# Kernel optimization log

Hardware: AMD Instinct MI355X
Metric: run time of the kernel (lower is better)

The kernel has to match this reference:

```python
import jax
import jax.numpy as jnp
from jax import lax

D_MODEL = 1024
BATCH = 4
SEQ = 4096
DEPTH = 2
DEC_BATCH = 128
DEC_SEQ = 1
PAST_LEN = 2048
PAGE_SIZE = 128

N_A_LAYERS = DEPTH // 2
N_B_LAYERS = DEPTH - N_A_LAYERS
POOL_WINDOWS = (2, 4, 8, 16)
N_POOL_GROUPS = len(POOL_WINDOWS)
POOL_GROUP_DIM = D_MODEL // N_POOL_GROUPS
POOL_BUF = max(POOL_WINDOWS) - 1
N_HEADS = 16
HEAD_DIM = D_MODEL // N_HEADS
N_KV_HEADS = 4
Q_PER_KV = N_HEADS // N_KV_HEADS
N_BRANCH = 3
CMP_BLOCK = 32
CMP_STRIDE = 16
CMP_HIDDEN = 2 * HEAD_DIM
SEL_BLOCK = 64
N_SELECT = 16
WINDOW = 512
D_FF = 4 * D_MODEL
Q_BLOCK = 64
RMS_EPS = 1e-6
FORCED_PRIORITY = 1e6


def _rmsnorm(x, g):
    xf = x.astype(jnp.float32)
    y = xf * lax.rsqrt(jnp.mean(xf * xf, axis=-1, keepdims=True) + RMS_EPS)
    return (y * g.astype(jnp.float32)).astype(x.dtype)


def _mlp_block(x, g, w_up, w_down):
    h = jnp.square(jax.nn.relu(_rmsnorm(x, g) @ w_up))
    return x + h @ w_down


def _alibi_slopes():
    return jnp.exp2(-8.0 * (jnp.arange(N_HEADS, dtype=jnp.float32) + 1.0) / N_HEADS)


def _pool_mix(u, w, scale):
    b, l, _ = u.shape
    uf = u.astype(jnp.float32).reshape(b, l, N_POOL_GROUPS, POOL_GROUP_DIM)
    cs = jnp.concatenate([jnp.zeros_like(uf[:, :1]), jnp.cumsum(uf, axis=1)], axis=1)
    t = jnp.arange(l)
    means = []
    for gi, win in enumerate(POOL_WINDOWS):
        lo = jnp.maximum(t + 1 - win, 0)
        cnt = jnp.minimum(t + 1, win).astype(jnp.float32)
        means.append((cs[:, 1:, gi] - cs[:, lo, gi]) / cnt[None, :, None])
    diff = (jnp.stack(means, axis=2) - uf).astype(u.dtype)
    y = jnp.einsum('blgc,gcd->blgd', diff, w).reshape(b, l, D_MODEL)
    return y * scale


def _pool_layer(x, past_rows, g, w, scale):
    u = _rmsnorm(x, g)
    t = x.shape[1]
    ucat = u if past_rows is None else jnp.concatenate([past_rows.astype(u.dtype), u], axis=1)
    y = _pool_mix(ucat, w, scale)[:, -t:]
    return x + y, ucat[:, -POOL_BUF:]


def _shared_kv(x, g, w_kv):
    b, t, _ = x.shape
    return (_rmsnorm(x, g) @ w_kv).reshape(b, t, N_BRANCH, 2, N_KV_HEADS, HEAD_DIM)


def _compress(rows, pe, w1, w2):
    b, l, g, d = rows.shape
    r = CMP_BLOCK // CMP_STRIDE
    n_sub = l // CMP_STRIDE
    n_cmp = n_sub - r + 1
    sub = rows[:, : n_sub * CMP_STRIDE].reshape(b, n_sub, CMP_STRIDE, g, d)
    blocks = jnp.concatenate([sub[:, k:k + n_cmp] for k in range(r)], axis=2)
    blocks = blocks + pe[None, None, :, None, :].astype(rows.dtype)
    flat = blocks.transpose(0, 1, 3, 2, 4).reshape(b, n_cmp, g, CMP_BLOCK * d)
    return jax.nn.silu(flat @ w1) @ w2


def _sel_blocks(rows):
    b, l, g, d = rows.shape
    n_sel = -(-l // SEL_BLOCK)
    rows = jnp.pad(rows, ((0, 0), (0, n_sel * SEL_BLOCK - l), (0, 0), (0, 0)))
    return rows.reshape(b, n_sel, SEL_BLOCK, g, d).transpose(0, 3, 1, 2, 4)


def _kv_summaries(rows, cmp_pe, cmp_w1, cmp_w2):
    kc = _compress(rows[:, :, 0, 0], cmp_pe[0], cmp_w1[0], cmp_w2[0])
    vc = _compress(rows[:, :, 0, 1], cmp_pe[1], cmp_w1[1], cmp_w2[1])
    ks = _sel_blocks(rows[:, :, 1, 0])
    vs = _sel_blocks(rows[:, :, 1, 1])
    return kc, vc, ks, vs


def _masked_softmax(s, mask):
    s = jnp.where(mask, s, -jnp.inf)
    m = jnp.max(s, axis=-1, keepdims=True)
    m = jnp.where(jnp.isfinite(m), m, 0.0)
    e = jnp.where(mask, jnp.exp(s - m), 0.0)
    return e / jnp.maximum(jnp.sum(e, axis=-1, keepdims=True), 1e-30)


def _query_side(x, g, w_qg, b_gate):
    b, t, _ = x.shape
    h = _rmsnorm(x, g) @ w_qg
    q = h[..., : N_HEADS * HEAD_DIM].reshape(b, t, N_HEADS, HEAD_DIM)
    gate = jax.nn.sigmoid((h[..., N_HEADS * HEAD_DIM:] + b_gate).astype(jnp.float32))
    return q, gate.reshape(b, t, N_HEADS, N_BRANCH)


def _nsa_attend(q, gate, pos_q, kc, vc, ks_blk, vs_blk, kw, vw, pos_w, slopes):
    b, c = q.shape[:2]
    n_cmp = kc.shape[1]
    n_sel = ks_blk.shape[2]
    dt = q.dtype
    f32 = jnp.float32
    qg = (q * HEAD_DIM ** -0.5).reshape(b, c, N_KV_HEADS, Q_PER_KV, HEAD_DIM)
    sl = slopes.reshape(N_KV_HEADS, Q_PER_KV)[None, None, :, :, None]
    tq = pos_q[:, None]

    cmp_end = jnp.arange(n_cmp) * CMP_STRIDE + (CMP_BLOCK - 1)
    dist_c = (tq - cmp_end[None, :]).astype(f32)
    s_c = jnp.einsum('bcgrd,bngd->bcgrn', qg, kc).astype(f32) - sl * dist_c[None, :, None, None, :]
    p_c = _masked_softmax(s_c, (dist_c >= 0)[None, :, None, None, :])
    o_c = jnp.einsum('bcgrn,bngd->bcgrd', p_c.astype(dt), vc)

    sub = jnp.arange(n_cmp)[:, None] + jnp.arange(CMP_BLOCK // CMP_STRIDE)[None, :]
    cmp_to_sel = jax.nn.one_hot(sub * CMP_STRIDE // SEL_BLOCK, n_sel, dtype=f32).sum(axis=1)
    imp = jnp.einsum('bcgrn,ns->bcgs', p_c, cmp_to_sel)
    blk = jnp.arange(n_sel)[None, :]
    cur = (pos_q // SEL_BLOCK)[:, None]
    forced = (blk == 0) | (blk == cur) | (blk == cur - 1)
    valid = blk * SEL_BLOCK <= tq
    pri = jnp.where(valid[None, :, None, :], jnp.where(forced[None, :, None, :], FORCED_PRIORITY, imp), -1.0)
    _, idx = lax.top_k(pri, min(N_SELECT, n_sel))
    n_k = idx.shape[-1]
    bi = jnp.arange(b)[:, None, None, None]
    gi = jnp.arange(N_KV_HEADS)[None, None, :, None]
    kb = ks_blk[bi, gi, idx]
    vb = vs_blk[bi, gi, idx]
    kpos = idx[..., None] * SEL_BLOCK + jnp.arange(SEL_BLOCK)
    dist_s = (pos_q[None, :, None, None, None] - kpos).astype(f32)[:, :, :, None]
    s_s = jnp.einsum('bcgrd,bcgkjd->bcgrkj', qg, kb).astype(f32) - sl[..., None] * dist_s
    p_s = _masked_softmax(s_s.reshape(b, c, N_KV_HEADS, Q_PER_KV, n_k * SEL_BLOCK),
                          (dist_s >= 0).reshape(b, c, N_KV_HEADS, 1, n_k * SEL_BLOCK))
    o_s = jnp.einsum('bcgrm,bcgmd->bcgrd', p_s.astype(dt),
                     vb.reshape(b, c, N_KV_HEADS, n_k * SEL_BLOCK, HEAD_DIM))

    dist_w = tq - pos_w[None, :]
    mask_w = (dist_w >= 0) & (dist_w < WINDOW) & (pos_w[None, :] >= 0)
    s_w = jnp.einsum('bcgrd,blgd->bcgrl', qg, kw).astype(f32) - sl * dist_w.astype(f32)[None, :, None, None, :]
    p_w = _masked_softmax(s_w, mask_w[None, :, None, None, :])
    o_w = jnp.einsum('bcgrl,blgd->bcgrd', p_w.astype(dt), vw)

    g = gate.reshape(b, c, N_KV_HEADS, Q_PER_KV, N_BRANCH)
    o = (g[..., 0:1] * o_c.astype(f32) + g[..., 1:2] * o_s.astype(f32) + g[..., 2:3] * o_w.astype(f32))
    return o.astype(dt).reshape(b, c, N_HEADS * HEAD_DIM)


def _nsa_prompt(q, gate, kc, vc, ks_blk, vs_blk, win_rows, slopes):
    b, t = q.shape[:2]
    n_chunks = t // Q_BLOCK
    win_pad = jnp.pad(win_rows, ((0, 0), (WINDOW, 0), (0, 0), (0, 0), (0, 0)))

    def chunk(args):
        ci, qc, gc = args
        c0 = ci * Q_BLOCK
        w = lax.dynamic_slice_in_dim(win_pad, c0, WINDOW + Q_BLOCK, axis=1)
        pos_q = c0 + jnp.arange(Q_BLOCK)
        pos_w = c0 - WINDOW + jnp.arange(WINDOW + Q_BLOCK)
        return _nsa_attend(qc, gc, pos_q, kc, vc, ks_blk, vs_blk, w[:, :, 0], w[:, :, 1], pos_w, slopes)

    qc = q.reshape(b, n_chunks, Q_BLOCK, N_HEADS, HEAD_DIM).swapaxes(0, 1)
    gc = gate.reshape(b, n_chunks, Q_BLOCK, N_HEADS, N_BRANCH).swapaxes(0, 1)
    out = lax.map(chunk, (jnp.arange(n_chunks, dtype=jnp.int32), qc, gc))
    return out.swapaxes(0, 1).reshape(b, t, N_HEADS * HEAD_DIM)


def setup_inputs(seed: int = 0) -> dict:
    key = jax.random.key(seed)
    ks = jax.random.split(key, 24)
    nrm = jax.random.normal
    f32 = jnp.float32
    n_pages = PAST_LEN // PAGE_SIZE
    n_used = DEC_BATCH * n_pages
    n_phys = n_used + n_used // 4
    win_buf = min(WINDOW, PAST_LEN)
    qg_out = N_HEADS * HEAD_DIM + N_BRANCH * N_HEADS
    kv_out = N_BRANCH * 2 * N_KV_HEADS * HEAD_DIM
    page_table = jax.random.permutation(ks[5], n_phys)[:n_used].astype(jnp.int32).reshape(DEC_BATCH, n_pages)
    return {
        'x_prompt': nrm(ks[0], (BATCH, SEQ, D_MODEL), f32),
        'x_sample': nrm(ks[1], (DEC_BATCH, DEC_SEQ, D_MODEL), f32),
        'state_pool': nrm(ks[2], (DEC_BATCH, N_A_LAYERS, POOL_BUF, D_MODEL), f32),
        'cache_kv_pages': nrm(ks[3], (n_phys, PAGE_SIZE, 2, 2, N_KV_HEADS, HEAD_DIM), f32),
        'state_win': nrm(ks[4], (DEC_BATCH, win_buf, 2, N_KV_HEADS, HEAD_DIM), f32),
        'page_table': page_table,
        'norm_mix': 1.0 + 0.02 * nrm(ks[6], (DEPTH, D_MODEL), f32),
        'norm_mlp': 1.0 + 0.02 * nrm(ks[7], (DEPTH, D_MODEL), f32),
        'w_up': nrm(ks[8], (DEPTH, D_MODEL, D_FF), f32) * D_MODEL ** -0.5,
        'w_down': nrm(ks[9], (DEPTH, D_FF, D_MODEL), f32) * D_FF ** -0.5,
        'pool_w': nrm(ks[10], (N_A_LAYERS, N_POOL_GROUPS, POOL_GROUP_DIM, POOL_GROUP_DIM), f32) * POOL_GROUP_DIM ** -0.5,
        'pool_scale': 1.0 + 0.02 * nrm(ks[11], (N_A_LAYERS, D_MODEL), f32),
        'norm_kv': 1.0 + 0.02 * nrm(ks[12], (D_MODEL,), f32),
        'w_kv': nrm(ks[13], (D_MODEL, kv_out), f32) * D_MODEL ** -0.5,
        'cmp_pe': 0.1 * nrm(ks[14], (2, CMP_BLOCK, HEAD_DIM), f32),
        'cmp_w1': nrm(ks[15], (2, CMP_BLOCK * HEAD_DIM, CMP_HIDDEN), f32) * (CMP_BLOCK * HEAD_DIM) ** -0.5,
        'cmp_w2': nrm(ks[16], (2, CMP_HIDDEN, HEAD_DIM), f32) * CMP_HIDDEN ** -0.5,
        'w_qg': nrm(ks[17], (N_B_LAYERS, D_MODEL, qg_out), f32) * D_MODEL ** -0.5,
        'b_gate': 0.01 * nrm(ks[18], (N_B_LAYERS, N_BRANCH * N_HEADS), f32),
        'w_o': nrm(ks[19], (N_B_LAYERS, N_HEADS * HEAD_DIM, D_MODEL), f32) * (N_HEADS * HEAD_DIM) ** -0.5,
        'norm_final': 1.0 + 0.02 * nrm(ks[20], (D_MODEL,), f32),
    }


def reference(x_prompt, x_sample, state_pool, cache_kv_pages, state_win, page_table,
              norm_mix, norm_mlp, w_up, w_down, pool_w, pool_scale, norm_kv, w_kv,
              cmp_pe, cmp_w1, cmp_w2, w_qg, b_gate, w_o, norm_final):
    slopes = _alibi_slopes()

    xp = x_prompt
    pool_p = []
    for layer in range(DEPTH):
        if layer < N_A_LAYERS:
            xp, rows = _pool_layer(xp, None, norm_mix[layer], pool_w[layer], pool_scale[layer])
            pool_p.append(rows)
        else:
            if layer == N_A_LAYERS:
                kv_p = _shared_kv(xp, norm_kv, w_kv)
                kv_rows_p = kv_p[:, :, :2]
                kc_p, vc_p, ks_p, vs_p = _kv_summaries(kv_rows_p, cmp_pe, cmp_w1, cmp_w2)
                win_rows_p = kv_p[:, :, 2]
                win_new_p = win_rows_p[:, -min(WINDOW, xp.shape[1]):]
            j = layer - N_A_LAYERS
# ... rest of the reference not shown
```

## Files before the change

kernel.hip:

```cpp
#include <hip/hip_runtime.h>
#include <hip/hip_bf16.h>
#include <cstdio>
#include <cstdint>
#include <cmath>

#ifndef MK_MULTI
#define MK_MULTI 0
#endif

constexpr int D = 1024, FF = 4096, SEQ = 4096, NB = 4, DB = 128, PAST = 2048;
constexpr int MP = NB * SEQ;
constexpr int MT = MP + DB;
constexpr int MPAD = 16640;
constexpr int NKVQG = 2816;
constexpr int CMP_ROWS_P = NB * 256 * 4;
constexpr int CMP_ROWS_S = DB * 128 * 4;
constexpr int CMP_ROWS = CMP_ROWS_P + CMP_ROWS_S;
constexpr float RMS_EPS = 1e-6f;
constexpr float LOG2E = 1.4426950408889634f;
constexpr float QSCALE = 0.125f * LOG2E;

namespace pg8 {
#define PG8_LAS __attribute__((address_space(3)))
typedef unsigned short bf16_t;
typedef short bf16x8 __attribute__((ext_vector_type(8)));
typedef float f32x4 __attribute__((ext_vector_type(4)));
typedef float f32x2 __attribute__((ext_vector_type(2)));
typedef unsigned u32x4 __attribute__((ext_vector_type(4)));
typedef unsigned u32x2 __attribute__((ext_vector_type(2)));
constexpr int BM = 256, BK = 64, HALF = 128, HTB = HALF * BK * 2, STAGE_BYTES = 8 * HTB, NXCD = 8, WGM = 8;

__host__ __device__ __forceinline__ int lds_byte(int r, int c) { const int st = (r >> 4) * 2 + (c >> 5), rr = r & 15, cc = c & 31, ob = rr * 64 + cc * 2; return st * 1024 + (ob ^ (((ob >> 9) & 1) << 5)); }
__host__ __device__ __forceinline__ void stage_rc(int b, int& R, int& C) { const int st = b / 1024, sb = b % 1024, swz = sb ^ (((sb >> 9) & 1) << 5); R = (st >> 1) * 16 + swz / 64; C = (st & 1) * 32 + (swz % 64) / 2; }
__host__ __device__ __forceinline__ int perm32(int rho) { const int n = rho >> 4, i = rho & 15; return 8 * (i >> 2) + 4 * n + (i & 3); }

struct Unit { int pm, pn; };
struct Gemm { const bf16_t* A; const bf16_t* Bt; int M, N, K, lda, ldb; size_t a_pn_off; };

struct StaticOrder {
    int nM, nN, nwg, G, c;
    __host__ __device__ void init(int M, int N, int G_, int c_) { nM = M / BM; nN = N / BM; nwg = nM * nN; G = G_; c = c_; }
    __host__ __device__ bool next(int i, Unit& u) const {
        const long L = (long)i * G + c; if (L >= nwg) return false;
        int wgid = (int)L; { const int q = nwg / NXCD, r = nwg % NXCD, xcd = wgid % NXCD, off = wgid / NXCD; wgid = (xcd < r ? xcd * (q + 1) : r * (q + 1) + (xcd - r) * q) + off; }
        const int nig = WGM * nN, gid = wgid / nig, fm = gid * WGM, gsz = (nM - fm) < WGM ? (nM - fm) : WGM;
        u.pm = fm + ((wgid % nig) % gsz); u.pn = (wgid % nig) / gsz; return true;
    }
    __device__ __forceinline__ void a_ready(const Unit&) const {}
    __device__ __forceinline__ void done(const Unit&) const {}
};

__device__ __forceinline__ unsigned cvt_pk_bf16(float lo, float hi) { unsigned r; asm volatile("v_cvt_pk_bf16_f32 %0, %1, %2" : "=v"(r) : "v"(lo), "v"(hi)); return r; }

__device__ __forceinline__ float row_rstd(const float* rs, int row) {
    const f32x4* p = (const f32x4*)(rs + (size_t)row * 16); const f32x4 a = p[0], b = p[1], c = p[2], d = p[3];
    const float s = ((a[0] + a[1]) + (a[2] + a[3])) + ((b[0] + b[1]) + (b[2] + b[3])) + ((c[0] + c[1]) + (c[2] + c[3])) + ((d[0] + d[1]) + (d[2] + d[3]));
    return 1.0f / sqrtf(s * (1.0f / 1024.0f) + RMS_EPS);
}

struct EpiResid {
    static constexpr bool PERM = false, AFTER_DRAIN = false;
    const float* base_p; const float* base_s;
    float* X; bf16_t* XB; float* RS; const float* scale;
    __device__ __forceinline__ void operator()(const f32x4 (&acc)[2][2][4][2], const Unit& u, int wr, int wc, int fr, int fq) const {
        const int col0 = u.pn * BM + wc * 32 + 4 * fq;
        f32x4 sc[2][2];
#pragma unroll
        for (int bj = 0; bj < 2; ++bj)
#pragma unroll
            for (int n = 0; n < 2; ++n) sc[bj][n] = scale ? *(const f32x4*)(scale + col0 + bj * HALF + n * 16) : (f32x4){1.f, 1.f, 1.f, 1.f};
#pragma unroll
        for (int ai = 0; ai < 2; ++ai) {
            if (u.pm * BM + ai * HALF >= MT) continue;
#pragma unroll
            for (int m = 0; m < 4; ++m) {
                const int row = u.pm * BM + ai * HALF + wr * 64 + m * 16 + fr;
                const float* bp = (row < MP) ? base_p + (size_t)row * D : base_s + (size_t)(row - MP) * D;
                float ss = 0.f;
#pragma unroll
                for (int bj = 0; bj < 2; ++bj)
#pragma unroll
                    for (int n = 0; n < 2; ++n) {
                        const int col = col0 + bj * HALF + n * 16;
                        const f32x4 v = *(const f32x4*)(bp + col) + acc[ai][bj][m][n] * sc[bj][n];
                        *(f32x4*)(X + (size_t)row * D + col) = v;
                        u32x2 w; w.x = cvt_pk_bf16(v[0], v[1]); w.y = cvt_pk_bf16(v[2], v[3]);
                        *(u32x2*)(XB + (size_t)row * D + col) = w;
                        ss += (v[0] * v[0] + v[1] * v[1]) + (v[2] * v[2] + v[3] * v[3]);
                    }
                ss += __shfl_xor(ss, 16); ss += __shfl_xor(ss, 32);
                if (fq == 0) RS[(size_t)row * 16 + u.pn * 4 + wc] = ss;
            }
        }
    }
};

struct EpiUp {
    static constexpr bool PERM = true, AFTER_DRAIN = false;
    bf16_t* H; const float* RS;
    __device__ __forceinline__ void operator()(const f32x4 (&acc)[2][2][4][2], const Unit& u, int wr, int wc, int fr, int fq) const {
        const int col0 = u.pn * BM + wc * 32 + 8 * fq;
#pragma unroll
        for (int ai = 0; ai < 2; ++ai) {
            if (u.pm * BM + ai * HALF >= MT) continue;
#pragma unroll
            for (int m = 0; m < 4; ++m) {
                const int row = u.pm * BM + ai * HALF + wr * 64 + m * 16 + fr;
                const float rstd = row_rstd(RS, row);
#pragma unroll
                for (int bj = 0; bj < 2; ++bj) {
                    f32x4 v0 = acc[ai][bj][m][0] * rstd, v1 = acc[ai][bj][m][1] * rstd;
#pragma unroll
                    for (int e = 0; e < 4; ++e) { const float a = fmaxf(v0[e], 0.f), b = fmaxf(v1[e], 0.f); v0[e] = a * a; v1[e] = b * b; }
                    u32x4 w; w.x = cvt_pk_bf16(v0[0], v0[1]); w.y = cvt_pk_bf16(v0[2], v0[3]); w.z = cvt_pk_bf16(v1[0], v1[1]); w.w = cvt_pk_bf16(v1[2], v1[3]);
                    *(u32x4*)(H + (size_t)row * FF + col0 + bj * HALF) = w;
                }
            }
        }
    }
};

struct EpiKvqg {
    static constexpr bool PERM = true, AFTER_DRAIN = false;
    const float* RS; const float* bgate;
    float* kv_p; float* kv_s; float* win_p; float* win_s;
    bf16_t* CMPA; bf16_t* KVS; bf16_t* KVW; bf16_t* Q; float* GATE;
    __device__ __forceinline__ void operator()(const f32x4 (&acc)[2][2][4][2], const Unit& u, int wr, int wc, int fr, int fq) const {
        const int pn = u.pn;
#pragma unroll
        for (int ai = 0; ai < 2; ++ai) {
            if (u.pm * BM + ai * HALF >= MT) continue;
#pragma unroll
            for (int m = 0; m < 4; ++m) {
                const int row = u.pm * BM + ai * HALF + wr * 64 + m * 16 + fr;
                const float rstd = row_rstd(RS, row);
                const bool prompt = row < MP; const int b = prompt ? (row >> 12) : (row - MP), t = row & (SEQ - 1);
#pragma unroll
                for (int bj = 0; bj < 2; ++bj) {
// ... 442 lines not shown
            SC_COMPUTE(1);
            if (tt + 2 < 16) SC_STORE(av0, wv0, 0);
            __syncthreads();
        }
#undef SC_COMPUTE
#undef SC_LOAD
#undef SC_STORE
        float* prow = P + (size_t)kv * CMP_ROWS * 256 + (size_t)(CMP_ROWS_P + (b * 128 + 32 * jb) * 4 + 32 * rb + r) * 256 + 128 * nh + 4 * h;
#pragma unroll
        for (int nt = 0; nt < 4; ++nt)
#pragma unroll
            for (int g4 = 0; g4 < 4; ++g4) *(f32x4*)(prow + 32 * nt + 8 * g4) = (f32x4){acc[nt][4 * g4], acc[nt][4 * g4 + 1], acc[nt][4 * g4 + 2], acc[nt][4 * g4 + 3]};
    }
}

constexpr int W2T_STR = 136;
__device__ __forceinline__ void p6_combine(Frame& F, int part, int cu, int ncu) {
    LAS bf16* W2T = (LAS bf16*)F.lds;
    LAS float* CBL = (LAS float*)(F.lds + 2 * 64 * W2T_STR * 2);
    const float* P = WSP(float, WS_CMPP); bf16* KC = WSP(bf16, WS_KC); float* KCS = WSP(float, WS_KCS);
    for (int i = F.tid; i < 2 * 128 * 64; i += 512) { const int kv = i >> 13, k = (i >> 6) & 127, d = i & 63; W2T[(kv * 64 + d) * W2T_STR + k] = (bf16)f2bf(F.cmp_w2[i]); }
    if (F.tid < 256) CBL[F.tid] = WSP(float, WS_CBIAS)[F.tid];
    __syncthreads();
    const int lane = F.lane, ml = lane & 15, fq = lane >> 4;
    const int gw = cu * NWAVES + F.wave, NGW = ncu * NWAVES;
    constexpr int NT_P = CMP_ROWS_P / 16, NT_S = CMP_ROWS_S / 16;
    const bool prompt = part == 1; const int ntp = prompt ? NT_P : NT_S;
    for (int task = gw; task < 2 * ntp; task += NGW) {
        const int kv = task / ntp, r0 = (task % ntp) * 16;
        const int prow = (prompt ? r0 : CMP_ROWS_P + r0) + ml; const int nimask = prompt ? 255 : 127;
        const int ro = r0 + ml, i_blk = (ro >> 2) & nimask; const bool valid = i_blk < nimask;
        const float* plo = P + (size_t)kv * CMP_ROWS * 256 + (size_t)prow * 256 + 8 * fq; const float* phi = plo + 4 * 256 + 128;
        f32x4 lo[4][2], hi[4][2];
#pragma unroll
        for (int ks = 0; ks < 4; ++ks) { lo[ks][0] = *(const f32x4*)(plo + 32 * ks); lo[ks][1] = *(const f32x4*)(plo + 32 * ks + 4); hi[ks][0] = *(const f32x4*)(phi + 32 * ks); hi[ks][1] = *(const f32x4*)(phi + 32 * ks + 4); }
        bf16x8 hb[4];
#pragma unroll
        for (int ks = 0; ks < 4; ++ks) { f32x4 z[2];
#pragma unroll
            for (int e = 0; e < 2; ++e) { z[e] = lo[ks][e] + hi[ks][e] + *(const LAS f32x4*)(CBL + kv * 128 + 32 * ks + 8 * fq + 4 * e);
#pragma unroll
                for (int q = 0; q < 4; ++q) { const float zz = z[e][q]; z[e][q] = valid ? zz / (1.0f + __expf(-zz)) : 0.f; } }
            hb[ks] = cvt8(z[0], z[1]); }
#pragma unroll
        for (int db = 0; db < 4; ++db) { f32x4 acc = (f32x4){0.f, 0.f, 0.f, 0.f};
#pragma unroll
            for (int ks = 0; ks < 4; ++ks) { const bf16x8 a = *(const LAS bf16x8*)(W2T + (kv * 64 + 16 * db + ml) * W2T_STR + 32 * ks + 8 * fq); acc = __builtin_amdgcn_mfma_f32_16x16x32_bf16(a, hb[ks], acc, 0, 0, 0); }
            const int g = ro & 3, d0 = 16 * db + 4 * fq;
            if (prompt) { const int b = ro >> 10; v2u o; o.x = cvtpk(acc[0], acc[1]); o.y = cvtpk(acc[2], acc[3]); *(v2u*)(KC + ((size_t)((kv * 4 + b) * 4 + g) * 256 + i_blk) * 64 + d0) = o; }
            else { const int b = ro >> 9; *(f32x4*)(KCS + ((size_t)((kv * 128 + b) * 4 + g) * 128 + i_blk) * 64 + d0) = acc; } }
    }
}

constexpr int AT_K = 0, AT_V = 64 * KSTR, AT_BUF = 2 * 64 * KSTR  , AT_T = 2 * AT_BUF, AT_TS = 66, AT_U = AT_T + 64 * AT_TS * 4, AT_SEL = AT_U + 64 * AT_TS * 4, AT_WUNI = AT_SEL + 512, AT_END = AT_WUNI + 64;
static_assert(AT_END <= RING_BYTES, "attention LDS");

__device__ __forceinline__ v4i16_t vtr(const LAS unsigned char* p) { return __builtin_amdgcn_ds_read_tr16_b64_v4i16((LAS v4i16_t*)p); }

struct KvRegs { v4u k, v; };
__device__ __forceinline__ void load_kv(Frame& F, KvRegs& R, const bf16* ksrc, const bf16* vsrc, int pitch) {
    const int key = F.tid >> 3, ch = F.tid & 7;
    R.k = *(const v4u*)(ksrc + (size_t)key * pitch + ch * 8);
    R.v = *(const v4u*)(vsrc + (size_t)key * pitch + ch * 8);
}
__device__ __forceinline__ void store_kv(Frame& F, const KvRegs& R, int buf) {
    const int key = F.tid >> 3, ch = F.tid & 7;
    *(LAS v4u*)(F.lds + buf * AT_BUF + AT_K + key * KSTR + ch * 16) = R.k;
    *(LAS v4u*)(F.lds + buf * AT_BUF + AT_V + key * KSTR + ch * 16) = R.v;
}

constexpr float ATT_THR = 8.0f;
template <int MODE>
__device__ __forceinline__ void attn_tile(Frame& F, bool MASKED, int buf, const bf16x8 (&qf)[4], int relb, float slope2, bool rowok, float& m, float& l, bool& any, f32x16& o0, f32x16& o1,
                                          float mfin, float invl, LAS float* Tq, LAS float* Uq, int sig0) {
    const int lane = F.lane, r = lane & 31, h = lane >> 5;
    const LAS unsigned char* Kt = F.lds + buf * AT_BUF + AT_K; const LAS unsigned char* Vt = F.lds + buf * AT_BUF + AT_V;
    constexpr int PM = (MODE <= 1) ? 16 : 1;
    const float NEG = -INFINITY;
    float c0 = slope2 * (float)relb - ((MODE == 1) ? mfin : m);
    if (!rowok) c0 = NEG;
    const float k32 = slope2 * (float)(32 * PM);
    f32x16 p0, p1;
#pragma unroll
    for (int i = 0; i < 16; ++i) { p0[i] = fmaf(slope2, (float)(PM * ((i & 3) + 8 * (i >> 2))), c0); p1[i] = p0[i] + k32; }
#pragma unroll
    for (int ks = 0; ks < 4; ++ks) {
        const bf16x8 a0 = *(const LAS bf16x8*)(Kt + r * KSTR + ks * 32 + h * 16);
        const bf16x8 a1 = *(const LAS bf16x8*)(Kt + (32 + r) * KSTR + ks * 32 + h * 16);
        p0 = __builtin_amdgcn_mfma_f32_32x32x16_bf16(a0, qf[ks], p0, 0, 0, 0);
        p1 = __builtin_amdgcn_mfma_f32_32x32x16_bf16(a1, qf[ks], p1, 0, 0, 0);
    }
    if (MASKED) {
#pragma unroll
        for (int i = 0; i < 16; ++i) {
            const int kofs = PM * ((i & 3) + 8 * (i >> 2));
            const int rel0 = relb + kofs, rel1 = rel0 + PM * 32;
            bool ok0 = rel0 <= 0, ok1 = rel1 <= 0;
            if (MODE == 3) { ok0 = ok0 && rel0 > -512; ok1 = ok1 && rel1 > -512; }
            p0[i] = ok0 ? p0[i] : NEG; p1[i] = ok1 ? p1[i] : NEG;
        }
    }
    if (MODE == 1) {
#pragma unroll
        for (int i = 0; i < 16; ++i) { p0[i] = __builtin_amdgcn_exp2f(p0[i]) * invl; p1[i] = __builtin_amdgcn_exp2f(p1[i]) * invl; }
#pragma unroll
        for (int hf = 0; hf < 2; ++hf)
#pragma unroll
            for (int g4 = 0; g4 < 4; ++g4) {
                const float pa = hf ? p1[4 * g4] : p0[4 * g4], pb = hf ? p1[4 * g4 + 1] : p0[4 * g4 + 1], pc = hf ? p1[4 * g4 + 2] : p0[4 * g4 + 2], pd = hf ? p1[4 * g4 + 3] : p0[4 * g4 + 3];
                float tv = 2.f * ((pa + pb) + pc) + pd, uv = pd;
                tv += __shfl_xor(tv, 1); uv += __shfl_xor(uv, 1); tv += __shfl_xor(tv, 2); uv += __shfl_xor(uv, 2);
                const int sg = sig0 + 8 * hf + 2 * g4 + h;
                if ((lane & 3) == 0) { Tq[sg] = tv; Uq[sg + 1] = uv; }
            }
    } else {
        float mxa = fmaxf(fmaxf(p0[0], p0[1]), p1[0]), mxb = fmaxf(fmaxf(p0[2], p0[3]), p1[1]); mxa = fmaxf(fmaxf(mxa, p1[2]), p1[3]);
#pragma unroll
        for (int i = 4; i < 16; i += 4) { mxa = fmaxf(fmaxf(mxa, p0[i]), p0[i + 1]); mxb = fmaxf(fmaxf(mxb, p0[i + 2]), p0[i + 3]); mxa = fmaxf(fmaxf(mxa, p1[i]), p1[i + 1]); mxb = fmaxf(fmaxf(mxb, p1[i + 2]), p1[i + 3]); }
        float mx = fmaxf(mxa, mxb); mx = fmaxf(mx, __shfl_xor(mx, 32));
        const bool need = (mx > ATT_THR) || (!any && mx > NEG);
        if (__any(need)) {
            const float dl = need ? mx : 0.f; const float f = any ? __builtin_amdgcn_exp2f(-dl) : 1.f;
            m += dl; l *= f;
#pragma unroll
            for (int i = 0; i < 16; ++i) { p0[i] -= dl; p1[i] -= dl; }
            if (MODE >= 2) {
#pragma unroll
                for (int i = 0; i < 16; ++i) { o0[i] *= f; o1[i] *= f; } }
        }
        any = any || (mx > NEG);
        float rs0 = 0.f, rs1 = 0.f;
#pragma unroll
        for (int i = 0; i < 16; ++i) { p0[i] = __builtin_amdgcn_exp2f(p0[i]); p1[i] = __builtin_amdgcn_exp2f(p1[i]); rs0 += p0[i]; rs1 += p1[i]; }
        l += rs0 + rs1;
        if (MODE == 0) return;
    }
    const LAS unsigned char* vb = Vt + (((lane & 15) >> 2) + 4 * h) * KSTR + (16 * ((lane >> 4) & 1) + 4 * (lane & 3)) * 2;
#pragma unroll
    for (int sp = 0; sp < 4; ++sp) {
        v4u pw;
        if (sp < 2) { const int b8 = 8 * sp; pw.x = cvtpk(p0[b8], p0[b8 + 1]); pw.y = cvtpk(p0[b8 + 2], p0[b8 + 3]); pw.z = cvtpk(p0[b8 + 4], p0[b8 + 5]); pw.w = cvtpk(p0[b8 + 6], p0[b8 + 7]); }
        else { const int b8 = 8 * (sp - 2); pw.x = cvtpk(p1[b8], p1[b8 + 1]); pw.y = cvtpk(p1[b8 + 2], p1[b8 + 3]); pw.z = cvtpk(p1[b8 + 4], p1[b8 + 5]); pw.w = cvtpk(p1[b8 + 6], p1[b8 + 7]); }
        const bf16x8 pbf = __builtin_bit_cast(bf16x8, pw);
#pragma unroll
        for (int db = 0; db < 2; ++db) {
            const v4i16_t lo = vtr(vb + (16 * sp) * KSTR + 64 * db), hi = vtr(vb + (16 * sp + 8) * KSTR + 64 * db);
            const bf16x8 vf = (bf16x8){lo[0], lo[1], lo[2], lo[3], hi[0], hi[1], hi[2], hi[3]};
            if (db == 0) o0 = __builtin_amdgcn_mfma_f32_32x32x16_bf16(vf, pbf, o0, 0, 0, 0);
            else o1 = __builtin_amdgcn_mfma_f32_32x32x16_bf16(vf, pbf, o1, 0, 0, 0);
        }
    }
}

struct BgCopy {
    size_t base; int k, pend; f32x4 v0;
    __device__ __forceinline__ void init(Frame& F) { const int b = F.vcu >> 1, hb = F.vcu & 1; k = (F.G == 256) ? 0 : 64; pend = 0; base = (size_t)b * 65536 + hb * 32704; }
    __device__ __forceinline__ void step(Frame& F) {
        const f32x4* src = (const f32x4*)F.state_win + base + 128 + F.tid; f32x4* dst = (f32x4*)(F.out + OUT_WIN_S) + base + F.tid;
        if (pend) { if (k - 1 < 63 || F.tid < 448) dst[512 * (k - 1)] = v0; pend = 0; }
        if (k < 64) { if (k < 63 || F.tid < 448) v0 = src[512 * k]; k += 1; pend = 1; }
    }
    __device__ __forceinline__ void finish(Frame& F) { while (k < 64 || pend) step(F); }
};

__device__ __forceinline__ void attn_prompt_unit(Frame& F, BgCopy& BG, int b, int g, int qb) {
    const int lane = F.lane, r = lane & 31, h = lane >> 5, w = F.wave;
    const int c0 = qb * 64, cur = qb, ql = 8 * w + (r >> 2), tq = c0 + ql, hd = g * 4 + (r & 3);
    const bf16* Q = WSP(bf16, WS_Q); const bf16* KVS = WSP(bf16, WS_KVS); const bf16* KVW = WSP(bf16, WS_KVW); const bf16* KC = WSP(bf16, WS_KC); const float* GATE = WSP(float, WS_GATE);
    bf16* O = WSP(bf16, WS_DIFF);
    const size_t row = (size_t)b * SEQ + tq;
    bf16x8 qf[4];
#pragma unroll
    for (int ks = 0; ks < 4; ++ks) qf[ks] = *(const bf16x8*)(Q + row * D + hd * 64 + ks * 16 + h * 8);
    const float slope2 = exp2f(-0.5f * (float)(hd + 1)) * LOG2E;
    const float g0 = GATE[row * 48 + hd * 3 + 0], g1 = GATE[row * 48 + hd * 3 + 1], g2 = GATE[row * 48 + hd * 3 + 2];
    LAS float* T = (LAS float*)(F.lds + AT_T); LAS float* U = (LAS float*)(F.lds + AT_U);
    LAS unsigned* SELM = (LAS unsigned*)(F.lds + AT_SEL); LAS unsigned* WUNI = (LAS unsigned*)(F.lds + AT_WUNI);
    for (int i = F.tid; i < 2 * 64 * AT_TS; i += 512) T[i] = 0.f;
    f32x16 of0, of1, o0, o1;
#pragma unroll
    for (int i = 0; i < 16; ++i) { of0[i] = 0.f; of1[i] = 0.f; o0[i] = 0.f; o1[i] = 0.f; }
    const float NEG = -INFINITY;
    const int nmax = c0 / 16 + 2;
    const int ntile = (nmax >= 255 ? 254 : nmax) / 64 + 1;
    const bf16* kc = KC + (size_t)((0 * 4 + b) * 4 + g) * 256 * 64; const bf16* vc = KC + (size_t)((1 * 4 + b) * 4 + g) * 256 * 64;
    float m = 0.f, l = 0.f; bool any = false;
    KvRegs R; int cb = 0;
    load_kv(F, R, kc, vc, 64); __syncthreads(); store_kv(F, R, 0); __syncthreads();
    for (int tl = 0; tl < ntile; ++tl) {
        const bool more = tl + 1 < ntile; BG.step(F);
        if (more) load_kv(F, R, kc + (size_t)(tl + 1) * 64 * 64, vc + (size_t)(tl + 1) * 64 * 64, 64); else load_kv(F, R, kc, vc, 64);
        attn_tile<0>(F, !(1024 * tl + 1039 <= c0 + 8 * w), cb, qf, 16 * 64 * tl + 31 + 16 * 4 * h - tq, slope2, true, m, l, any, o0, o1, 0.f, 0.f, nullptr, nullptr, 0);
        store_kv(F, R, cb ^ 1); __syncthreads(); cb ^= 1;
    }
    { const float lt = l + __shfl_xor(l, 32); const float invl = lt > 0.f ? 1.0f / lt : 0.f;
      LAS float* Tq = T + ql * AT_TS; LAS float* Uq = U + ql * AT_TS;
      for (int tl = 0; tl < ntile; ++tl) {
          const bool more = tl + 1 < ntile;
          if (more) load_kv(F, R, kc + (size_t)(tl + 1) * 64 * 64, vc + (size_t)(tl + 1) * 64 * 64, 64);
// ... 263 lines not shown
#pragma unroll
        for (int j = 0; j < NKS; ++j) { a[j] = *(const bf16x8*)(wrow + 16 * j);
            if (F32B) { x0[j] = *(const f32x4*)(b32 + 16 * j); x1[j] = *(const f32x4*)(b32 + 16 * j + 4); } else bb[j] = *(const bf16x8*)(b16 + 16 * j); }
        f32x16 acc; float ssq = 0.f;
#pragma unroll
        for (int i = 0; i < 16; ++i) acc[i] = 0.f;
#pragma unroll
        for (int j = 0; j < NKS; ++j) {
            if (F32B) { ssq += (x0[j][0] * x0[j][0] + x0[j][1] * x0[j][1]) + (x0[j][2] * x0[j][2] + x0[j][3] * x0[j][3]) + (x1[j][0] * x1[j][0] + x1[j][1] * x1[j][1]) + (x1[j][2] * x1[j][2] + x1[j][3] * x1[j][3]); bb[j] = cvt8(x0[j], x1[j]); }
            acc = __builtin_amdgcn_mfma_f32_32x32x16_bf16(a[j], bb[j], acc, 0, 0, 0);
        }
        __syncthreads();
#pragma unroll
        for (int i = 0; i < 16; ++i) RED[(w * 16 + i) * 64 + lane] = acc[i];
        if (F32B) SSQ[w * 64 + lane] = ssq;
        __syncthreads();
        if (w < 4) {
            f32x4 v = (f32x4){0.f, 0.f, 0.f, 0.f};
#pragma unroll
            for (int ww = 0; ww < 8; ++ww)
#pragma unroll
                for (int e = 0; e < 4; ++e) v[e] += RED[(ww * 16 + 4 * w + e) * 64 + lane];
            float rstd = 1.f;
            if (F32B) { float q = 0.f;
#pragma unroll
                for (int ww = 0; ww < 8; ++ww) q += SSQ[ww * 64 + r] + SSQ[ww * 64 + 32 + r];
                rstd = 1.0f / sqrtf(q * (1.0f / D) + RMS_EPS); }
            const int col = n0 + 8 * w + 4 * h;
            if (KIND == SG_POOL) {
                *(f32x4*)(X + (size_t)row * D + col) = *(const f32x4*)(F.x_s + (size_t)b * D + col) + v * *(const f32x4*)(F.pool_scale + col);
            } else if (KIND == SG_UP) {
                v = v * rstd;
#pragma unroll
                for (int e = 0; e < 4; ++e) { const float t = fmaxf(v[e], 0.f); v[e] = t * t; }
                v2u o; o.x = cvtpk(v[0], v[1]); o.y = cvtpk(v[2], v[3]); *(v2u*)(WSP(bf16, WS_H) + (size_t)row * FF + col) = o;
            } else if (KIND == SG_DOWN || KIND == SG_WO) {
#pragma unroll
                for (int e = 0; e < 4; ++e) unsafeAtomicAdd(X + (size_t)row * D + col + e, v[e]);
            } else {
                v = v * rstd; v2u o; o.x = cvtpk(v[0], v[1]); o.y = cvtpk(v[2], v[3]);
                if (n0 < 1024) { *(f32x4*)(F.out + OUT_KV_S + (size_t)b * D + col) = v; if (n0 >= 512) *(v2u*)(WSP(bf16, WS_KVS) + (size_t)row * 512 + col - 512) = o; }
                else if (n0 < 1536) { *(v2u*)(WSP(bf16, WS_KVW) + (size_t)row * 512 + col - 1024) = o; *(f32x4*)(F.out + OUT_WIN_S + ((size_t)b * 512 + 511) * 512 + col - 1024) = v; }
                else if (n0 < 2560) { *(v2u*)(WSP(bf16, WS_Q) + (size_t)row * D + col - 1536) = o; }
                else if (col < 2608) { float* gp = WSP(float, WS_GATE) + (size_t)row * 48 + col - 2560;
#pragma unroll
                    for (int e = 0; e < 4; ++e) gp[e] = 1.0f / (1.0f + __expf(-(v[e] + F.b_gate[col - 2560 + e]))); }
            }
        }
    }
    VM_WAIT(); __syncthreads();
}

__device__ __forceinline__ void p11_final(Frame& F) {
    const int gw = F.vcu * NWAVES + F.wave, NGW = F.G * NWAVES, lane = F.lane; const float* X = WSP(float, WS_X);
    for (int row = gw; row < MT; row += NGW) {
        const f32x4* xr = (const f32x4*)(X + (size_t)row * D) + lane; f32x4 v[4]; float ss = 0.f;
#pragma unroll
        for (int j = 0; j < 4; ++j) { v[j] = xr[64 * j]; ss += (v[j][0] * v[j][0] + v[j][1] * v[j][1]) + (v[j][2] * v[j][2] + v[j][3] * v[j][3]); }
        const float rstd = 1.0f / sqrtf(wave_sum(ss) * (1.0f / D) + RMS_EPS);
        float* o = (row < MP) ? F.out + OUT_Y_P + (size_t)row * D : F.out + OUT_Y_S + (size_t)(row - MP) * D;
#pragma unroll
        for (int j = 0; j < 4; ++j) *((f32x4*)o + lane + 64 * j) = v[j] * rstd * *((const f32x4*)F.norm_final + lane + 64 * j);
    }
}

constexpr int NPHASE = 12;
struct Args { const void* in[21]; float* out; unsigned char* ws; int ph_lo, ph_hi; };
__global__ void __launch_bounds__(NWAVES * 64, 2) yoco_fwd(Args args) {
    extern __shared__ __attribute__((aligned(16))) unsigned char lds[];
    Frame F;
    F.lds = (LAS unsigned char*)lds;
    F.tid = threadIdx.x; F.lane = F.tid & 63; F.wave = __builtin_amdgcn_readfirstlane(F.tid >> 6);
    F.G = gridDim.x; { const int bx = blockIdx.x; F.vcu = (F.G % 8 == 0) ? (bx % 8) * (F.G / 8) + bx / 8 : bx; }
    F.x_p = (const float*)args.in[0]; F.x_s = (const float*)args.in[1]; F.state_pool = (const float*)args.in[2]; F.cache = (const float*)args.in[3]; F.state_win = (const float*)args.in[4];
    F.page_table = (const int*)args.in[5]; F.norm_mix = (const float*)args.in[6]; F.norm_mlp = (const float*)args.in[7]; F.w_up = (const float*)args.in[8]; F.w_down = (const float*)args.in[9];
    F.pool_w = (const float*)args.in[10]; F.pool_scale = (const float*)args.in[11]; F.norm_kv = (const float*)args.in[12]; F.w_kv = (const float*)args.in[13]; F.cmp_pe = (const float*)args.in[14];
    F.cmp_w1 = (const float*)args.in[15]; F.cmp_w2 = (const float*)args.in[16]; F.w_qg = (const float*)args.in[17]; F.b_gate = (const float*)args.in[18]; F.w_o = (const float*)args.in[19];
    F.norm_final = (const float*)args.in[20]; F.out = args.out; F.ws = args.ws;
    volatile LAS unsigned* MISC = (volatile LAS unsigned*)(F.lds + MISC_OFF);
    for (int u = F.tid; u < (LDS_BYTES - RING_BYTES) / 4; u += NWAVES * 64) ((LAS unsigned*)(F.lds + RING_BYTES))[u] = 0u;
    __syncthreads();
    unsigned* ctl = (unsigned*)(F.ws + WS_CTL);
#if MK_MULTI
#define GRID_BAR() do { } while (0)
#else
    XcdBarrier bar = xcd_barrier_post(ctl + CW_BAR, MISC + 8);
#define GRID_BAR() xcd_barrier(bar)
#endif
    const int lo = args.ph_lo, hi = args.ph_hi;
#define IN(k) (lo <= (k) && (k) < hi)
#define SEAM(k) do { if (IN(k) && IN((k) + 1)) GRID_BAR(); } while (0)
    using namespace pg8;
    float* X = WSP(float, WS_X); bf16* XB = WSP(bf16, WS_XB); float* RS = WSP(float, WS_RS);

    if (IN(0)) { for (int rep = 0; rep < REP(0); ++rep) { p0_prologue(F); __syncthreads(); } } SEAM(0);
    if (IN(1)) {
        for (int rep = 0; rep < REP(16); ++rep) small_gemm<SG_POOL>(F, 0);
        Gemm g{WSP(bf16_t, WS_DIFF), WSP(bf16_t, WS_WPOOL), MP, 1024, 256, 1024, 256, (size_t)512}; StaticOrder S; S.init(MP, 1024, F.G, (int)blockIdx.x);
        EpiResid E{F.x_p, F.x_s, X, XB, RS, F.pool_scale};
        gemm_phase<EpiResid, StaticOrder, true, true>(F.lds, g, S, E);
    } SEAM(1);
    if (IN(2)) {
        for (int rep = 0; rep < REP(14); ++rep) small_gemm<SG_UP>(F, 0);
        Gemm g{XB, WSP(bf16_t, WS_WUP), MP, FF, D, D, D, (size_t)0}; StaticOrder S; S.init(MP, FF, F.G, (int)blockIdx.x);
        EpiUp E{WSP(bf16_t, WS_H), RS};
        for (int rep = 0; rep < REP(2); ++rep) { gemm_phase<EpiUp, StaticOrder, true, true>(F.lds, g, S, E); __syncthreads(); }
    } SEAM(2);
    if (IN(3)) {
        small_gemm<SG_DOWN>(F, 0);
        Gemm g{WSP(bf16_t, WS_H), WSP(bf16_t, WS_WDN), MP, D, FF, FF, FF, (size_t)0}; StaticOrder S; S.init(MP, D, F.G, (int)blockIdx.x);
        EpiResid E{X, X + (size_t)MP * D, X, XB, RS, nullptr};
        gemm_phase<EpiResid, StaticOrder, true, true>(F.lds, g, S, E);
    } SEAM(3);
    if (IN(4)) {
        for (int rep = 0; rep < REP(15); ++rep) small_gemm<SG_KVQG>(F, 0);
        if ((blockIdx.x & 1) == 0) p5_sample_compress(F, ctl + CW_QUEUE, 4);
        Gemm g{XB, WSP(bf16_t, WS_WKVQG), MP, NKVQG, D, D, D, (size_t)0}; StaticOrder S; S.init(MP, NKVQG, F.G, (int)blockIdx.x);
        EpiKvqg E{RS, F.b_gate, F.out + OUT_KV_P, F.out + OUT_KV_S, F.out + OUT_WIN_P, F.out + OUT_WIN_S, WSP(bf16_t, WS_CMPA), WSP(bf16_t, WS_KVS), WSP(bf16_t, WS_KVW), WSP(bf16_t, WS_Q), WSP(float, WS_GATE)};
        gemm_phase<EpiKvqg, StaticOrder, true, true>(F.lds, g, S, E);
        __syncthreads();
        p5_sample_compress(F, ctl + CW_QUEUE, 1 << 30);
    } SEAM(4);
    if (IN(5)) {
        Gemm g{WSP(bf16_t, WS_CMPA), WSP(bf16_t, WS_W1CAT), CMP_ROWS_P, 512, D, D, D, (size_t)CMP_ROWS * D * 2}; StaticOrder S; S.init(CMP_ROWS_P, 512, F.G, (int)blockIdx.x);
        EpiCmp E{WSP(float, WS_CMPP)};
        gemm_phase<EpiCmp, StaticOrder, true, true>(F.lds, g, S, E);
        __syncthreads();
        if (F.G > 32) { if ((int)blockIdx.x >= 32) p6_combine(F, 0, (int)blockIdx.x - 32, F.G - 32); } else p6_combine(F, 0, (int)blockIdx.x, F.G);
    } SEAM(5);
    if (IN(6)) { p6_combine(F, 1, (int)blockIdx.x, F.G); } SEAM(6);
    if (IN(7)) { p7_attention(F); } SEAM(7);
    if (IN(8)) {
        small_gemm<SG_WO>(F, 0);
        Gemm g{WSP(bf16_t, WS_DIFF), WSP(bf16_t, WS_WO), MP, D, D, D, D, (size_t)0}; StaticOrder S; S.init(MP, D, F.G, (int)blockIdx.x);
        EpiResid E{X, X + (size_t)MP * D, X, XB, RS, nullptr};
        gemm_phase<EpiResid, StaticOrder, true, true>(F.lds, g, S, E);
    } SEAM(8);
    if (IN(9)) {
        small_gemm<SG_UP>(F, 1);
        Gemm g{XB, WSP(bf16_t, WS_WUP) + (size_t)FF * D, MP, FF, D, D, D, (size_t)0}; StaticOrder S; S.init(MP, FF, F.G, (int)blockIdx.x);
        EpiUp E{WSP(bf16_t, WS_H), RS};
        gemm_phase<EpiUp, StaticOrder, true, true>(F.lds, g, S, E);
    } SEAM(9);
    if (IN(10)) {
        small_gemm<SG_DOWN>(F, 1);
        Gemm g{WSP(bf16_t, WS_H), WSP(bf16_t, WS_WDN) + (size_t)D * FF, MP, D, FF, FF, FF, (size_t)0}; StaticOrder S; S.init(MP, D, F.G, (int)blockIdx.x);
        EpiResid E{X, X + (size_t)MP * D, X, XB, RS, nullptr};
        gemm_phase<EpiResid, StaticOrder, true, true>(F.lds, g, S, E);
    } SEAM(10);
    if (IN(11)) { p11_final(F); }
#undef IN
#undef SEAM
}

extern "C" void kernel_launch(void* const* d_in, const int* in_sizes, int n_in, void* d_out, int out_size, void* d_ws, size_t ws_size, hipStream_t stream) {
    static int grid = 0;
    if (grid == 0) {
        if (n_in != 21 || (size_t)out_size != OUT_TOTAL || ws_size < WS_END) { fprintf(stderr, "kernel_launch: unexpected sizes n_in %d out %d ws %zu\n", n_in, out_size, ws_size); grid = -1; return; }
        int dev = 0, cus = 0, per_cu = 0;
        if (hipGetDevice(&dev) != hipSuccess || hipDeviceGetAttribute(&cus, hipDeviceAttributeMultiprocessorCount, dev) != hipSuccess) { grid = -1; return; }
        if (hipFuncSetAttribute((const void*)yoco_fwd, hipFuncAttributeMaxDynamicSharedMemorySize, LDS_BYTES) != hipSuccess) { fprintf(stderr, "kernel_launch: hipFuncSetAttribute failed\n"); grid = -1; return; }
        if (hipOccupancyMaxActiveBlocksPerMultiprocessor(&per_cu, (const void*)yoco_fwd, NWAVES * 64, LDS_BYTES) != hipSuccess || per_cu < 1) fprintf(stderr, "kernel_launch: occupancy query says %d\n", per_cu);
        (void)hipGetLastError();
        grid = cus;
    }
    if (grid < 0) return;
    (void)hipMemsetAsync((char*)d_ws + WS_CTL, 0, CTL_ZERO_BYTES, stream);
    Args a{};
    for (int i = 0; i < 21; ++i) a.in[i] = d_in[i];
    a.out = (float*)d_out; a.ws = (unsigned char*)d_ws;
#if MK_MULTI
    for (int p = 0; p < NPHASE; ++p) { a.ph_lo = p; a.ph_hi = p + 1; hipLaunchKernelGGL(yoco_fwd, dim3(grid), dim3(NWAVES * 64), LDS_BYTES, stream, a); }
#else
    a.ph_lo = 0; a.ph_hi = NPHASE;
    hipLaunchKernelGGL(yoco_fwd, dim3(grid), dim3(NWAVES * 64), LDS_BYTES, stream, a);
#endif
    const hipError_t le = hipPeekAtLastError();
    if (le != hipSuccess) fprintf(stderr, "kernel_launch: launch failed: %s\n", hipGetErrorName(le));
}
```

Before: 1.580 ms.

## Keep prompt residual stream in bf16 only and pad V tile LDS stride

```diff
diff --git a/kernel.hip b/kernel.hip
--- a/kernel.hip
+++ b/kernel.hip
@@ -60,8 +60,7 @@
 
 struct EpiResid {
     static constexpr bool PERM = false, AFTER_DRAIN = false;
-    const float* base_p; const float* base_s;
-    float* X; bf16_t* XB; float* RS; const float* scale;
+    const float* base_f; bf16_t* XB; float* RS; const float* scale;
     __device__ __forceinline__ void operator()(const f32x4 (&acc)[2][2][4][2], const Unit& u, int wr, int wc, int fr, int fq) const {
         const int col0 = u.pn * BM + wc * 32 + 4 * fq;
         f32x4 sc[2][2];
@@ -71,19 +70,19 @@
             for (int n = 0; n < 2; ++n) sc[bj][n] = scale ? *(const f32x4*)(scale + col0 + bj * HALF + n * 16) : (f32x4){1.f, 1.f, 1.f, 1.f};
 #pragma unroll
         for (int ai = 0; ai < 2; ++ai) {
-            if (u.pm * BM + ai * HALF >= MT) continue;
 #pragma unroll
             for (int m = 0; m < 4; ++m) {
                 const int row = u.pm * BM + ai * HALF + wr * 64 + m * 16 + fr;
-                const float* bp = (row < MP) ? base_p + (size_t)row * D : base_s + (size_t)(row - MP) * D;
                 float ss = 0.f;
 #pragma unroll
                 for (int bj = 0; bj < 2; ++bj)
 #pragma unroll
                     for (int n = 0; n < 2; ++n) {
                         const int col = col0 + bj * HALF + n * 16;
-                        const f32x4 v = *(const f32x4*)(bp + col) + acc[ai][bj][m][n] * sc[bj][n];
-                        *(f32x4*)(X + (size_t)row * D + col) = v;
+                        f32x4 bv;
+                        if (base_f) bv = *(const f32x4*)(base_f + (size_t)row * D + col);
+                        else { const u32x2 q = *(const u32x2*)(XB + (size_t)row * D + col); bv = (f32x4){__builtin_bit_cast(float, q.x << 16), __builtin_bit_cast(float, q.x & 0xffff0000u), __builtin_bit_cast(float, q.y << 16), __builtin_bit_cast(float, q.y & 0xffff0000u)}; }
+                        const f32x4 v = bv + acc[ai][bj][m][n] * sc[bj][n];
                         u32x2 w; w.x = cvt_pk_bf16(v[0], v[1]); w.y = cvt_pk_bf16(v[2], v[3]);
                         *(u32x2*)(XB + (size_t)row * D + col) = w;
                         ss += (v[0] * v[0] + v[1] * v[1]) + (v[2] * v[2] + v[3] * v[3]);
@@ -632,7 +631,8 @@
     }
 }
 
-constexpr int AT_K = 0, AT_V = 64 * KSTR, AT_BUF = 2 * 64 * KSTR  , AT_T = 2 * AT_BUF, AT_TS = 66, AT_U = AT_T + 64 * AT_TS * 4, AT_SEL = AT_U + 64 * AT_TS * 4, AT_WUNI = AT_SEL + 512, AT_END = AT_WUNI + 64;
+constexpr int VSTR = 192;
+constexpr int AT_K = 0, AT_V = 64 * KSTR, AT_BUF = 64 * KSTR + 64 * VSTR  , AT_T = 2 * AT_BUF, AT_TS = 66, AT_U = AT_T + 64 * AT_TS * 4, AT_SEL = AT_U + 64 * AT_TS * 4, AT_WUNI = AT_SEL + 512, AT_END = AT_WUNI + 64;
 static_assert(AT_END <= RING_BYTES, "attention LDS");
 
 __device__ __forceinline__ v4i16_t vtr(const LAS unsigned char* p) { return __builtin_amdgcn_ds_read_tr16_b64_v4i16((LAS v4i16_t*)p); }
@@ -646,7 +646,7 @@
 __device__ __forceinline__ void store_kv(Frame& F, const KvRegs& R, int buf) {
     const int key = F.tid >> 3, ch = F.tid & 7;
     *(LAS v4u*)(F.lds + buf * AT_BUF + AT_K + key * KSTR + ch * 16) = R.k;
-    *(LAS v4u*)(F.lds + buf * AT_BUF + AT_V + key * KSTR + ch * 16) = R.v;
+    *(LAS v4u*)(F.lds + buf * AT_BUF + AT_V + key * VSTR + ch * 16) = R.v;
 }
 
 constexpr float ATT_THR = 8.0f;
@@ -715,7 +715,7 @@
         l += rs0 + rs1;
         if (MODE == 0) return;
     }
-    const LAS unsigned char* vb = Vt + (((lane & 15) >> 2) + 4 * h) * KSTR + (16 * ((lane >> 4) & 1) + 4 * (lane & 3)) * 2;
+    const LAS unsigned char* vb = Vt + (((lane & 15) >> 2) + 4 * h) * VSTR + (16 * ((lane >> 4) & 1) + 4 * (lane & 3)) * 2;
 #pragma unroll
     for (int sp = 0; sp < 4; ++sp) {
         v4u pw;
@@ -724,7 +724,7 @@
         const bf16x8 pbf = __builtin_bit_cast(bf16x8, pw);
 #pragma unroll
         for (int db = 0; db < 2; ++db) {
-            const v4i16_t lo = vtr(vb + (16 * sp) * KSTR + 64 * db), hi = vtr(vb + (16 * sp + 8) * KSTR + 64 * db);
+            const v4i16_t lo = vtr(vb + (16 * sp) * VSTR + 64 * db), hi = vtr(vb + (16 * sp + 8) * VSTR + 64 * db);
             const bf16x8 vf = (bf16x8){lo[0], lo[1], lo[2], lo[3], hi[0], hi[1], hi[2], hi[3]};
             if (db == 0) o0 = __builtin_amdgcn_mfma_f32_32x32x16_bf16(vf, pbf, o0, 0, 0, 0);
             else o1 = __builtin_amdgcn_mfma_f32_32x32x16_bf16(vf, pbf, o1, 0, 0, 0);
@@ -1094,11 +1094,17 @@
 }
 
 __device__ __forceinline__ void p11_final(Frame& F) {
-    const int gw = F.vcu * NWAVES + F.wave, NGW = F.G * NWAVES, lane = F.lane; const float* X = WSP(float, WS_X);
+    const int gw = F.vcu * NWAVES + F.wave, NGW = F.G * NWAVES, lane = F.lane; const float* X = WSP(float, WS_X); const bf16* XB = WSP(bf16, WS_XB);
     for (int row = gw; row < MT; row += NGW) {
-        const f32x4* xr = (const f32x4*)(X + (size_t)row * D) + lane; f32x4 v[4]; float ss = 0.f;
-#pragma unroll
-        for (int j = 0; j < 4; ++j) { v[j] = xr[64 * j]; ss += (v[j][0] * v[j][0] + v[j][1] * v[j][1]) + (v[j][2] * v[j][2] + v[j][3] * v[j][3]); }
+        f32x4 v[4]; float ss = 0.f;
+        if (row < MP) { const v2u* xr = (const v2u*)(XB + (size_t)row * D) + lane;
+#pragma unroll
+            for (int j = 0; j < 4; ++j) { const v2u q = xr[64 * j]; v[j] = (f32x4){__builtin_bit_cast(float, q.x << 16), __builtin_bit_cast(float, q.x & 0xffff0000u), __builtin_bit_cast(float, q.y << 16), __builtin_bit_cast(float, q.y & 0xffff0000u)}; } }
+        else { const f32x4* xr = (const f32x4*)(X + (size_t)row * D) + lane;
+#pragma unroll
+            for (int j = 0; j < 4; ++j) v[j] = xr[64 * j]; }
+#pragma unroll
+        for (int j = 0; j < 4; ++j) ss += (v[j][0] * v[j][0] + v[j][1] * v[j][1]) + (v[j][2] * v[j][2] + v[j][3] * v[j][3]);
         const float rstd = 1.0f / sqrtf(wave_sum(ss) * (1.0f / D) + RMS_EPS);
         float* o = (row < MP) ? F.out + OUT_Y_P + (size_t)row * D : F.out + OUT_Y_S + (size_t)(row - MP) * D;
 #pragma unroll
@@ -1139,7 +1145,7 @@
     if (IN(1)) {
         for (int rep = 0; rep < REP(16); ++rep) small_gemm<SG_POOL>(F, 0);
         Gemm g{WSP(bf16_t, WS_DIFF), WSP(bf16_t, WS_WPOOL), MP, 1024, 256, 1024, 256, (size_t)512}; StaticOrder S; S.init(MP, 1024, F.G, (int)blockIdx.x);
-        EpiResid E{F.x_p, F.x_s, X, XB, RS, F.pool_scale};
+        EpiResid E{F.x_p, XB, RS, F.pool_scale};
         gemm_phase<EpiResid, StaticOrder, true, true>(F.lds, g, S, E);
     } SEAM(1);
     if (IN(2)) {
@@ -1151,7 +1157,7 @@
     if (IN(3)) {
         small_gemm<SG_DOWN>(F, 0);
         Gemm g{WSP(bf16_t, WS_H), WSP(bf16_t, WS_WDN), MP, D, FF, FF, FF, (size_t)0}; StaticOrder S; S.init(MP, D, F.G, (int)blockIdx.x);
-        EpiResid E{X, X + (size_t)MP * D, X, XB, RS, nullptr};
+        EpiResid E{nullptr, XB, RS, nullptr};
         gemm_phase<EpiResid, StaticOrder, true, true>(F.lds, g, S, E);
     } SEAM(3);
     if (IN(4)) {
@@ -1175,7 +1181,7 @@
     if (IN(8)) {
         small_gemm<SG_WO>(F, 0);
         Gemm g{WSP(bf16_t, WS_DIFF), WSP(bf16_t, WS_WO), MP, D, D, D, D, (size_t)0}; StaticOrder S; S.init(MP, D, F.G, (int)blockIdx.x);
-        EpiResid E{X, X + (size_t)MP * D, X, XB, RS, nullptr};
+        EpiResid E{nullptr, XB, RS, nullptr};
         gemm_phase<EpiResid, StaticOrder, true, true>(F.lds, g, S, E);
     } SEAM(8);
     if (IN(9)) {
@@ -1187,7 +1193,7 @@
     if (IN(10)) {
         small_gemm<SG_DOWN>(F, 1);
         Gemm g{WSP(bf16_t, WS_H), WSP(bf16_t, WS_WDN) + (size_t)D * FF, MP, D, FF, FF, FF, (size_t)0}; StaticOrder S; S.init(MP, D, F.G, (int)blockIdx.x);
-        EpiResid E{X, X + (size_t)MP * D, X, XB, RS, nullptr};
+        EpiResid E{nullptr, XB, RS, nullptr};
         gemm_phase<EpiResid, StaticOrder, true, true>(F.lds, g, S, E);
     } SEAM(10);
     if (IN(11)) { p11_final(F); }
```

Measured after the change: 1.489 ms. 5.8% less time.
